# Performance work log

Hardware: AMD Instinct MI355X
Metric: run time of the kernel (lower is better)

Reference implementation:

```python
"""Hybrid decoder trunk: two post-norm (DeepNorm) layers, each a Griffin-style gated parallel merge of an S5 diagonal state-space branch and a sliding-window grouped-query attention branch (learned sinks, shared T5 relative-position bias), followed by a squared-ReLU MLP. Sixteen learned meta tokens are prepended before layer 0 and dropped at the end.

Inputs: x (BATCH, SEQ, D_MODEL) float32 plus parameters (per-layer tensors stacked on a leading DEPTH axis).
Output: (BATCH, SEQ, D_MODEL).
"""
import math
import jax, jax.numpy as jnp
from jax import lax

D_MODEL = 2048
BATCH = 4
SEQ = 4096
DEPTH = 2

N_META = 16
BLOCK = 128
WINDOW = 128
META_PAD = BLOCK - N_META
HEAD_DIM = 64
N_Q_HEADS = 16
N_KV_HEADS = 4
Q_PER_KV = N_Q_HEADS // N_KV_HEADS
ATTN_WIDTH = N_Q_HEADS * HEAD_DIM
KV_WIDTH = N_KV_HEADS * HEAD_DIM
SSM_WIDTH = D_MODEL // 2
SSM_GROUP = 16
SSM_GROUPS = SSM_WIDTH // SSM_GROUP
SSM_STATE = 64
DT_MIN = 1e-3
DT_MAX = 1e-1
D_FF = 4 * D_MODEL
N_BUCKETS = 32
MAX_DISTANCE = 128
DN_ALPHA = (2 * DEPTH) ** 0.25
DN_BETA = (8 * DEPTH) ** -0.25
LN_EPS = 1e-5
NEG_INF = -1e30
IN_WIDTH = ATTN_WIDTH + 2 * KV_WIDTH + SSM_WIDTH + 2 * D_MODEL
SPLITS = [ATTN_WIDTH, ATTN_WIDTH + KV_WIDTH, ATTN_WIDTH + 2 * KV_WIDTH,
          ATTN_WIDTH + 2 * KV_WIDTH + SSM_WIDTH]


def layer_norm(x, g, b):
    xf = x.astype(jnp.float32)
    mu = jnp.mean(xf, axis=-1, keepdims=True)
    xc = xf - mu
    var = jnp.mean(xc * xc, axis=-1, keepdims=True)
    y = xc * lax.rsqrt(var + LN_EPS) * g.astype(jnp.float32) + b.astype(jnp.float32)
    return y.astype(x.dtype)


def t5_bucket(dist):
    n = jnp.maximum(dist, 0)
    max_exact = N_BUCKETS // 2
    nf = jnp.maximum(n, 1).astype(jnp.float32)
    large = max_exact + (jnp.log(nf / max_exact) / math.log(MAX_DISTANCE / max_exact)
                         * (N_BUCKETS - max_exact)).astype(jnp.int32)
    large = jnp.minimum(large, N_BUCKETS - 1)
    return jnp.where(n < max_exact, n, large)


def band_layout(n_blocks):
    blk = jnp.arange(n_blocks, dtype=jnp.int32)[:, None]
    j = jnp.arange(BLOCK, dtype=jnp.int32)[None, :]
    q_pos = blk * BLOCK + j
    k_meta = jnp.broadcast_to(j, (n_blocks, BLOCK))
    k_prev = (blk - 1) * BLOCK + j
    k_pos = jnp.concatenate([k_meta, k_prev, q_pos], axis=1)
    dist = q_pos[:, :, None] - k_pos[:, None, :]
    kp = k_pos[:, None, :]
    is_meta_seg = (jnp.arange(3 * BLOCK) < BLOCK)[None, None, :]
    meta_ok = kp >= META_PAD
    real_ok = (kp >= BLOCK) & (dist < WINDOW)
    valid = (dist >= 0) & jnp.where(is_meta_seg, meta_ok, real_ok)
    return dist, valid


def sliding_window_attention(q, k, v, attn_bias, sinks):
    b, lp, _ = q.shape
    nb = lp // BLOCK
    q = q.reshape(b, nb, BLOCK, N_KV_HEADS, Q_PER_KV, HEAD_DIM)

    def bands(t):
        t = t.reshape(b, nb, BLOCK, N_KV_HEADS, HEAD_DIM)
        meta = jnp.broadcast_to(t[:, :1], t.shape)
        prev = jnp.pad(t[:, :-1], ((0, 0), (1, 0), (0, 0), (0, 0), (0, 0)))
        return jnp.concatenate([meta, prev, t], axis=2)

    kb, vb = bands(k), bands(v)
    s = jnp.einsum('bnqkgd,bnskd->bnkgqs', q, kb).astype(jnp.float32) * (HEAD_DIM ** -0.5) + attn_bias
    sink = sinks.astype(jnp.float32).reshape(1, 1, N_KV_HEADS, Q_PER_KV, 1, 1)
    m = jnp.maximum(jnp.max(s, axis=-1, keepdims=True), sink)
    p = jnp.exp(s - m)
    p = p / (jnp.sum(p, axis=-1, keepdims=True) + jnp.exp(sink - m))
    o = jnp.einsum('bnkgqs,bnskd->bnqkgd', p.astype(vb.dtype), vb)
    return o.reshape(b, lp, ATTN_WIDTH)


def s5_mixer(u, lam_re, lam_im, log_step, b_re, b_im, c_re, c_im, d_skip, w_glu):
    bsz, L, _ = u.shape
    uf = u.astype(jnp.float32).reshape(bsz, L, SSM_GROUPS, SSM_GROUP)
    lr, li = lam_re.astype(jnp.float32), lam_im.astype(jnp.float32)
    dt = jnp.exp(log_step.astype(jnp.float32))[:, None]
    decay = jnp.exp(lr * dt)
    ar, ai = decay * jnp.cos(li * dt), decay * jnp.sin(li * dt)
    den = lr * lr + li * li
    nr, ni = ar - 1.0, ai
    zr = (nr * lr + ni * li) / den
    zi = (ni * lr - nr * li) / den
    br_, bi_ = b_re.astype(jnp.float32), b_im.astype(jnp.float32)
    bbar_re = zr[..., None] * br_ - zi[..., None] * bi_
    bbar_im = zr[..., None] * bi_ + zi[..., None] * br_
    xr = jnp.einsum('blgp,gnp->blgn', uf, bbar_re)
    xi = jnp.einsum('blgp,gnp->blgn', uf, bbar_im)
    a_r = jnp.broadcast_to(ar, (1, L) + ar.shape)
    a_i = jnp.broadcast_to(ai, (1, L) + ai.shape)

    def combine(e1, e2):
        a1r, a1i, b1r, b1i = e1
        a2r, a2i, b2r, b2i = e2
        return (a1r * a2r - a1i * a2i,
                a1r * a2i + a1i * a2r,
                a2r * b1r - a2i * b1i + b2r,
                a2r * b1i + a2i * b1r + b2i)

    _, _, hr, hi = lax.associative_scan(combine, (a_r, a_i, xr, xi), axis=1)
    y = (jnp.einsum('blgn,gpn->blgp', hr, c_re.astype(jnp.float32))
         - jnp.einsum('blgn,gpn->blgp', hi, c_im.astype(jnp.float32))
         + d_skip.astype(jnp.float32) * uf)
    y = jax.nn.gelu(y.reshape(bsz, L, SSM_WIDTH))
    y = y * jax.nn.sigmoid(y @ w_glu.astype(jnp.float32))
    return y.astype(u.dtype)


def hybrid_layer(h, attn_bias, in_proj, gate_b, sinks, lam_re, lam_im, log_step, b_re, b_im,
                 c_re, c_im, d_skip, w_glu, w_attn_up, w_ssm_up, w_out, ln_mix_g, ln_mix_b,
                 w_mlp_up, w_mlp_down, ln_mlp_g, ln_mlp_b):
    z = h @ in_proj
    q, k, v, u, g = jnp.split(z, SPLITS, axis=-1)
    gates = jax.nn.sigmoid((g + gate_b).astype(jnp.float32)).astype(h.dtype)
    g_attn, g_ssm = jnp.split(gates, 2, axis=-1)
    pad = ((0, 0), (META_PAD, 0), (0, 0))
    y_attn = sliding_window_attention(jnp.pad(q, pad), jnp.pad(k, pad), jnp.pad(v, pad),
                                      attn_bias, sinks)[:, META_PAD:]
    y_ssm = s5_mixer(u, lam_re, lam_im, log_step, b_re, b_im, c_re, c_im, d_skip, w_glu)
    mixed = (g_attn * (y_attn @ w_attn_up) + g_ssm * (y_ssm @ w_ssm_up)) @ w_out
    h = layer_norm(DN_ALPHA * h + mixed, ln_mix_g, ln_mix_b)
    f = jnp.square(jax.nn.relu(h @ w_mlp_up)) @ w_mlp_down
    return layer_norm(DN_ALPHA * h + f, ln_mlp_g, ln_mlp_b)


def setup_inputs(seed: int = 0) -> dict:
    key = jax.random.key(seed)
    ks = jax.random.split(key, 32)
    f32 = jnp.float32

    def nrm(k, shape, scale):
        return jax.random.normal(k, shape, f32) * scale

    G, N, P = SSM_GROUPS, SSM_STATE, SSM_GROUP
    n_idx = jnp.arange(N, dtype=f32)
    return {
        'x': nrm(ks[0], (BATCH, SEQ, D_MODEL), 1.0),
        'meta_tokens': nrm(ks[1], (N_META, D_MODEL), 1.0),
        'ln_emb_g': 1.0 + nrm(ks[2], (D_MODEL,), 0.02),
        'ln_emb_b': nrm(ks[3], (D_MODEL,), 0.02),
        'rel_bias': nrm(ks[4], (N_BUCKETS, N_Q_HEADS), 0.5),
        'in_proj': nrm(ks[5], (DEPTH, D_MODEL, IN_WIDTH), D_MODEL ** -0.5),
        'gate_b': nrm(ks[6], (DEPTH, 2 * D_MODEL), 0.02),
        'attn_sinks': nrm(ks[7], (DEPTH, N_Q_HEADS), 0.5),
        'ssm_lambda_re': -0.5 + nrm(ks[8], (DEPTH, G, N), 0.01),
        'ssm_lambda_im': math.pi * n_idx + nrm(ks[9], (DEPTH, G, N), 0.01),
        'ssm_log_step': jax.random.uniform(ks[10], (DEPTH, G), f32, math.log(DT_MIN), math.log(DT_MAX)),
        'ssm_b_re': nrm(ks[11], (DEPTH, G, N, P), (2 * P) ** -0.5),
        'ssm_b_im': nrm(ks[12], (DEPTH, G, N, P), (2 * P) ** -0.5),
        'ssm_c_re': nrm(ks[13], (DEPTH, G, P, N), 0.5 ** 0.5),
        'ssm_c_im': nrm(ks[14], (DEPTH, G, P, N), 0.5 ** 0.5),
        'ssm_d': nrm(ks[15], (DEPTH, G, P), 0.5),
        'ssm_w_glu': nrm(ks[16], (DEPTH, SSM_WIDTH, SSM_WIDTH), SSM_WIDTH ** -0.5),
        'w_attn_up': nrm(ks[17], (DEPTH, ATTN_WIDTH, D_MODEL), ATTN_WIDTH ** -0.5),
        'w_ssm_up': nrm(ks[18], (DEPTH, SSM_WIDTH, D_MODEL), SSM_WIDTH ** -0.5),
        'w_out': nrm(ks[19], (DEPTH, D_MODEL, D_MODEL), DN_BETA * D_MODEL ** -0.5),
        'ln_mix_g': 1.0 + nrm(ks[20], (DEPTH, D_MODEL), 0.02),
        'ln_mix_b': nrm(ks[21], (DEPTH, D_MODEL), 0.02),
        'w_mlp_up': nrm(ks[22], (DEPTH, D_MODEL, D_FF), D_MODEL ** -0.5),
        'w_mlp_down': nrm(ks[23], (DEPTH, D_FF, D_MODEL), DN_BETA * D_FF ** -0.5),
        'ln_mlp_g': 1.0 + nrm(ks[24], (DEPTH, D_MODEL), 0.02),
        'ln_mlp_b': nrm(ks[25], (DEPTH, D_MODEL), 0.02),
    }


def reference(x, meta_tokens, ln_emb_g, ln_emb_b, rel_bias, in_proj, gate_b, attn_sinks,
              ssm_lambda_re, ssm_lambda_im, ssm_log_step, ssm_b_re, ssm_b_im, ssm_c_re, ssm_c_im,
              ssm_d, ssm_w_glu, w_attn_up, w_ssm_up, w_out, ln_mix_g, ln_mix_b,
              w_mlp_up, w_mlp_down, ln_mlp_g, ln_mlp_b):
    bsz, seq, _ = x.shape
    meta = jnp.broadcast_to(meta_tokens[None].astype(x.dtype), (bsz, N_META, D_MODEL))
    h = layer_norm(jnp.concatenate([meta, x], axis=1), ln_emb_g, ln_emb_b)

    n_blocks = (seq + BLOCK) // BLOCK
    dist, valid = band_layout(n_blocks)
    bias = rel_bias.astype(jnp.float32)[t5_bucket(dist)]
    bias = bias.transpose(0, 3, 1, 2).reshape(n_blocks, N_KV_HEADS, Q_PER_KV, BLOCK, 3 * BLOCK)
    attn_bias = jnp.where(valid[:, None, None], bias, NEG_INF)

    for l in range(DEPTH):
        h = hybrid_layer(h, attn_bias, in_proj[l], gate_b[l], attn_sinks[l],
                         ssm_lambda_re[l], ssm_lambda_im[l], ssm_log_step[l],
                         ssm_b_re[l], ssm_b_im[l], ssm_c_re[l], ssm_c_im[l], ssm_d[l],
                         ssm_w_glu[l], w_attn_up[l], w_ssm_up[l], w_out[l],
                         ln_mix_g[l], ln_mix_b[l], w_mlp_up[l], w_mlp_down[l],
                         ln_mlp_g[l], ln_mlp_b[l])
    return h[:, N_META:]
```

## Files before the change

kernel.hip:

```cpp
#include <hip/hip_runtime.h>
#include <hip/hip_cooperative_groups.h>
#include <cstdio>
namespace cg = cooperative_groups;

#define LAS __attribute__((address_space(3)))
typedef unsigned short bf16_t;
typedef short bf16x8 __attribute__((ext_vector_type(8)));
typedef float f32x4 __attribute__((ext_vector_type(4)));
typedef float f32x2 __attribute__((ext_vector_type(2)));
typedef unsigned u32x4 __attribute__((ext_vector_type(4)));
typedef unsigned u32x2 __attribute__((ext_vector_type(2)));

constexpr int D = 2048, NB = 4, SEQ = 4096, NMETA = 16;
constexpr int MSEQ = NB * SEQ;
constexpr int MROWS = MSEQ + NB * NMETA;
constexpr int MPAD = 16640;
constexpr int INW = 6656, DFF = 8192, AW = 1024, KVW = 256, SW = 1024;
constexpr float DN_ALPHA = 1.41421356237f;
constexpr float LOG2E = 1.44269504089f;

constexpr size_t OFF_H32 = 0;
constexpr size_t SZ_H32 = (size_t)MPAD * D * 4;
constexpr size_t OFF_HB = OFF_H32 + SZ_H32;
constexpr size_t SZ_HB = (size_t)MPAD * D * 2;
constexpr size_t OFF_POOL = OFF_HB + SZ_HB;
constexpr size_t SZ_POOL = (size_t)MPAD * DFF * 2;
constexpr size_t PO_Q = 0;
constexpr size_t PO_K = PO_Q + (size_t)MPAD * AW * 2;
constexpr size_t PO_V = PO_K + (size_t)MPAD * KVW * 2;
constexpr size_t PO_U = PO_V + (size_t)MPAD * KVW * 2;
constexpr size_t PO_G = PO_U + (size_t)MPAD * SW * 2;
constexpr size_t PO_YA = PO_G + (size_t)MPAD * 4096 * 2;
static_assert(PO_YA + (size_t)MPAD * AW * 2 <= SZ_POOL, "pool");
constexpr size_t OFF_WT = OFF_POOL + SZ_POOL;
constexpr size_t SZ_WT = (size_t)2 * D * DFF * 2;
constexpr size_t WA_IN = 0;
constexpr size_t WA_GLU = WA_IN + (size_t)INW * D * 2;
constexpr size_t WA_AU = WA_GLU + (size_t)SW * SW * 2;
constexpr size_t WA_SU = WA_AU + (size_t)AW * D * 2;
constexpr size_t WA_OUT = WA_SU + (size_t)SW * D * 2;
static_assert(WA_OUT + (size_t)D * D * 2 <= SZ_WT, "wt");
constexpr size_t WB_UP = 0;
constexpr size_t WB_DN = (size_t)D * DFF * 2;
constexpr size_t OFF_SC = OFF_WT + SZ_WT;
constexpr size_t SZ_SC = (size_t)NB * 64 * 32 * 64 * 8;
constexpr size_t WS_END = OFF_SC + SZ_SC;

constexpr int LDS_BYTES = 140864;
#ifndef ONLY
#define ONLY -1
#endif
#ifndef MASK
#define MASK 0xFFFF
#endif
#define EN(k) (((MASK) >> (k)) & 1)

struct Args { const float* in[26]; float* out; unsigned char* ws; int ph_lo, ph_hi; };

__device__ __forceinline__ unsigned cvt_pk_bf16(float lo, float hi) { unsigned r; asm volatile("v_cvt_pk_bf16_f32 %0, %1, %2" : "=v"(r) : "v"(lo), "v"(hi)); return r; }
__device__ __forceinline__ float bflo(unsigned w) { return __uint_as_float(w << 16); }
__device__ __forceinline__ float bfhi(unsigned w) { return __uint_as_float(w & 0xffff0000u); }
__device__ __forceinline__ float bf2f(bf16_t v) { return __uint_as_float(((unsigned)v) << 16); }
__device__ __forceinline__ float sigmoid_f(float x) { return __builtin_amdgcn_rcpf(1.0f + __builtin_amdgcn_exp2f(-x * LOG2E)); }
template <int CTRL> __device__ __forceinline__ float dpp_f(float v) { return __int_as_float(__builtin_amdgcn_update_dpp(0, __float_as_int(v), CTRL, 0xf, 0xf, true)); }
__device__ __forceinline__ float row16_max(float v) { v = fmaxf(v, dpp_f<0xB1>(v)); v = fmaxf(v, dpp_f<0x4E>(v)); v = fmaxf(v, dpp_f<0x141>(v)); v = fmaxf(v, dpp_f<0x140>(v)); return v; }
__device__ __forceinline__ float row16_sum(float v) { v += dpp_f<0xB1>(v); v += dpp_f<0x4E>(v); v += dpp_f<0x141>(v); v += dpp_f<0x140>(v); return v; }
__device__ __forceinline__ float wave_sum(float v) { for (int o = 32; o > 0; o >>= 1) v += __shfl_xor(v, o); return v; }
__device__ __forceinline__ int t5_bucket(int n) {
    if (n < 16) return n;
    return 16 + (n >= 19) + (n >= 21) + (n >= 24) + (n >= 27) + (n >= 31) + (n >= 35) + (n >= 40) + (n >= 46) + (n >= 52) + (n >= 59) + (n >= 67) + (n >= 77) + (n >= 87) + (n >= 99) + (n >= 113);
}

namespace pg8 {
constexpr int BM = 256, BK = 64, HALF = 128, HTB = HALF * BK * 2, STAGE_BYTES = 8 * HTB, NXCD = 8, WGM = 8;
__device__ __forceinline__ int lds_byte(int r, int c) { const int st = (r >> 4) * 2 + (c >> 5), rr = r & 15, cc = c & 31, ob = rr * 64 + cc * 2; return st * 1024 + (ob ^ (((ob >> 9) & 1) << 5)); }
__device__ __forceinline__ void stage_rc(int b, int& R, int& C) { const int st = b / 1024, sb = b % 1024, swz = sb ^ (((sb >> 9) & 1) << 5); R = (st >> 1) * 16 + swz / 64; C = (st & 1) * 32 + (swz % 64) / 2; }
__device__ __forceinline__ int perm32(int rho) { const int n = rho >> 4, i = rho & 15; return 8 * (i >> 2) + 4 * n + (i & 3); }
struct Unit { int pm, pn; };
struct Gemm { const bf16_t* A; const bf16_t* Bt; int M, N, K; };
struct StaticOrder {
    int nM, nN, nwg, G, c;
    __device__ void init(int M, int N, int G_, int c_) { nM = M / BM; nN = N / BM; nwg = nM * nN; G = G_; c = c_; }
    __device__ bool next(int i, Unit& u) const {
        const long L = (long)i * G + c; if (L >= nwg) return false;
        int wgid = (int)L; { const int q = nwg / NXCD, r = nwg % NXCD, xcd = wgid % NXCD, off = wgid / NXCD; wgid = (xcd < r ? xcd * (q + 1) : r * (q + 1) + (xcd - r) * q) + off; }
        const int nig = WGM * nN, gid = wgid / nig, fm = gid * WGM, gsz = (nM - fm) < WGM ? (nM - fm) : WGM;
        u.pm = fm + ((wgid % nig) % gsz); u.pn = (wgid % nig) / gsz; return true;
    }
};
template <class Epi>
__device__ __forceinline__ void gemm_phase(LAS unsigned char* lds, const Gemm g, const StaticOrder& S, const Epi& E, const int tid) {
    const int wid = __builtin_amdgcn_readfirstlane(tid >> 6), lane = tid & 63, wr = wid >> 2, wc = wid & 3, fr = lane & 15, fq = lane >> 4;
    const int K = g.K, nt = K / BK;
    unsigned voffA[2], voffB[2];
#pragma unroll
    for (int i = 0; i < 2; ++i) { int R, C; stage_rc(tid * 16 + i * 8192, R, C); const int Rb = E.perm() ? ((R & ~31) + perm32(R & 31)) : R;
        voffA[i] = (unsigned)(R * K + C) * 2u; voffB[i] = (unsigned)(Rb * K + C) * 2u; }
    const size_t kstep = (size_t)(BK * 2);
    const size_t hstep = (size_t)HALF * K * 2;
// ... 71 lines not shown
    if (wr == 0) PG8_BAR;
    PG8_BAR;
#undef PG8_SA
#undef PG8_SB
#undef PG8_STAGE
#undef PG8_LDA
#undef PG8_LDB
#undef PG8_MMA
#undef PG8_WAIT_V
#undef PG8_WAIT_L
#undef PG8_BAR
#undef PG8_SCHED
}

typedef f32x4 Acc[2][2][4][2];
struct EpiAll {
    int mode;
    bf16_t* O; int ldc; const bf16_t* X; int ldx; float* H;
    bf16_t *Q, *Kb, *Vb, *U, *G; const float* gb;
    __device__ __forceinline__ bool perm() const { return mode != 5; }
    __device__ __forceinline__ void operator()(const Acc& acc, const Unit& u, int wr, int wc, int fr, int fq) const {
        if (mode == 5) {
            const int row0 = u.pm * BM + wr * 64 + fr, col0 = u.pn * BM + wc * 32 + 4 * fq;
#pragma unroll
            for (int ai = 0; ai < 2; ++ai)
#pragma unroll
                for (int m = 0; m < 4; ++m) { float* rowp = H + (size_t)(row0 + ai * HALF + m * 16) * D + col0;
#pragma unroll
                    for (int bj = 0; bj < 2; ++bj)
#pragma unroll
                        for (int n = 0; n < 2; ++n) { f32x4* p = (f32x4*)(rowp + bj * HALF + n * 16); const f32x4 h = *p; *p = h * DN_ALPHA + acc[ai][bj][m][n]; } }
            return;
        }
        bf16_t* base = O; int ld = ldc, colt = u.pn * BM; bool gate = false;
        if (mode == 0) { const int pn = u.pn;
            if (pn < 4) { base = Q; ld = AW; colt = pn * 256; }
            else if (pn == 4) { base = Kb; ld = KVW; colt = 0; }
            else if (pn == 5) { base = Vb; ld = KVW; colt = 0; }
            else if (pn < 10) { base = U; ld = SW; colt = (pn - 6) * 256; }
            else { base = G; ld = 4096; colt = (pn - 10) * 256; gate = true; } }
        const int row0 = u.pm * BM + wr * 64 + fr, col0 = colt + wc * 32 + 8 * fq;
        f32x4 bv[2][2];
#pragma unroll
        for (int bj = 0; bj < 2; ++bj)
#pragma unroll
            for (int n = 0; n < 2; ++n) bv[bj][n] = gate ? *(const f32x4*)(gb + col0 + bj * HALF + 4 * n) : (f32x4){0.f, 0.f, 0.f, 0.f};
#pragma unroll
        for (int ai = 0; ai < 2; ++ai)
#pragma unroll
            for (int m = 0; m < 4; ++m) { const size_t r = (size_t)(row0 + ai * HALF + m * 16);
#pragma unroll
                for (int bj = 0; bj < 2; ++bj) { f32x4 v0 = acc[ai][bj][m][0] + bv[bj][0], v1 = acc[ai][bj][m][1] + bv[bj][1];
                    bf16_t* op = base + r * ld + col0 + bj * HALF;
                    if (mode == 0) {
                        if (gate) {
#pragma unroll
                            for (int j = 0; j < 4; ++j) { v0[j] = sigmoid_f(v0[j]); v1[j] = sigmoid_f(v1[j]); } }
                    } else if (mode == 4) {
#pragma unroll
                        for (int j = 0; j < 4; ++j) { const float a0 = fmaxf(v0[j], 0.f), a1 = fmaxf(v1[j], 0.f); v0[j] = a0 * a0; v1[j] = a1 * a1; }
                    } else {
                        const u32x4 xw = *(const u32x4*)(X + r * ldx + col0 + bj * HALF);
                        const f32x4 x0 = {bflo(xw.x), bfhi(xw.x), bflo(xw.y), bfhi(xw.y)}, x1 = {bflo(xw.z), bfhi(xw.z), bflo(xw.w), bfhi(xw.w)};
                        if (mode == 1) {
#pragma unroll
                            for (int j = 0; j < 4; ++j) { v0[j] = x0[j] * sigmoid_f(v0[j]); v1[j] = x1[j] * sigmoid_f(v1[j]); }
                        } else { v0 = v0 * x0; v1 = v1 * x1;
                            if (mode == 3) { const u32x4 ow = *(const u32x4*)op;
                                const f32x4 o0 = {bflo(ow.x), bfhi(ow.x), bflo(ow.y), bfhi(ow.y)}, o1 = {bflo(ow.z), bfhi(ow.z), bflo(ow.w), bfhi(ow.w)};
                                v0 = v0 + o0; v1 = v1 + o1; } }
                    }
                    u32x4 w; w.x = cvt_pk_bf16(v0[0], v0[1]); w.y = cvt_pk_bf16(v0[2], v0[3]); w.z = cvt_pk_bf16(v1[0], v1[1]); w.w = cvt_pk_bf16(v1[2], v1[3]);
                    *(u32x4*)op = w; } }
    }
};
}

template <int MODE>
__device__ __forceinline__ void ln_phase(const float* x, const float* meta, const float* gam, const float* bet, float* H32, bf16_t* HB, float* out, int wave, int lane, int bid) {
    const int gw = bid * 8 + wave, nw = gridDim.x * 8;
    const int nrows = (MODE == 2) ? MSEQ : MPAD;
    for (int r = gw; r < nrows; r += nw) {
        const float* src;
        if (MODE == 0) src = (r < MSEQ) ? x + (size_t)r * D : (r < MROWS ? meta + (size_t)((r - MSEQ) & 15) * D : nullptr);
        else src = H32 + (size_t)r * D;
        f32x4 v[8];
        if (src) {
#pragma unroll
            for (int i = 0; i < 8; ++i) v[i] = *(const f32x4*)(src + i * 256 + lane * 4);
            float s = 0.f;
#pragma unroll
            for (int i = 0; i < 8; ++i) s += (v[i][0] + v[i][1]) + (v[i][2] + v[i][3]);
            const float mu = wave_sum(s) * (1.0f / D);
            float q = 0.f;
#pragma unroll
            for (int i = 0; i < 8; ++i) { v[i] = v[i] - mu; q += (v[i][0] * v[i][0] + v[i][1] * v[i][1]) + (v[i][2] * v[i][2] + v[i][3] * v[i][3]); }
            const float rstd = 1.0f / sqrtf(wave_sum(q) * (1.0f / D) + 1e-5f);
#pragma unroll
            for (int i = 0; i < 8; ++i) { const f32x4 g4 = *(const f32x4*)(gam + i * 256 + lane * 4), b4 = *(const f32x4*)(bet + i * 256 + lane * 4); v[i] = v[i] * rstd * g4 + b4; }
        } else {
#pragma unroll
            for (int i = 0; i < 8; ++i) v[i] = (f32x4){0.f, 0.f, 0.f, 0.f};
        }
        if (MODE == 2) {
#pragma unroll
            for (int i = 0; i < 8; ++i) *(f32x4*)(out + (size_t)r * D + i * 256 + lane * 4) = v[i];
        } else {
#pragma unroll
            for (int i = 0; i < 8; ++i) { *(f32x4*)(H32 + (size_t)r * D + i * 256 + lane * 4) = v[i];
                u32x2 w; w.x = cvt_pk_bf16(v[i][0], v[i][1]); w.y = cvt_pk_bf16(v[i][2], v[i][3]); *(u32x2*)(HB + (size_t)r * D + i * 256 + lane * 4) = w; }
        }
    }
}

__device__ __forceinline__ void convert_wt(const float* W, bf16_t* Wt, int K, int N, LAS unsigned char* lds, int tid, int bid) {
    LAS float* T = (LAS float*)lds;
    const int tn = N / 64, ntile = tn * (K / 64);
    for (int t = bid; t < ntile; t += gridDim.x) {
        const int k0 = (t / tn) * 64, n0 = (t % tn) * 64;
#pragma unroll
        for (int i = 0; i < 2; ++i) { const int idx = tid + i * 512, row = idx >> 4, c4 = idx & 15;
            const f32x4 v = *(const f32x4*)(W + (size_t)(k0 + row) * N + n0 + c4 * 4);
            T[row * 65 + c4 * 4 + 0] = v[0]; T[row * 65 + c4 * 4 + 1] = v[1]; T[row * 65 + c4 * 4 + 2] = v[2]; T[row * 65 + c4 * 4 + 3] = v[3]; }
        __syncthreads();
        { const int n = tid >> 3, k8 = tid & 7; float f[8];
#pragma unroll
            for (int e = 0; e < 8; ++e) f[e] = T[(k8 * 8 + e) * 65 + n];
            u32x4 w; w.x = cvt_pk_bf16(f[0], f[1]); w.y = cvt_pk_bf16(f[2], f[3]); w.z = cvt_pk_bf16(f[4], f[5]); w.w = cvt_pk_bf16(f[6], f[7]);
            *(u32x4*)(Wt + (size_t)(n0 + n) * K + k0 + k8 * 8) = w; }
        __syncthreads();
    }
}
__device__ __forceinline__ void convert_group_a(const Args& a, int l, unsigned char* wt, LAS unsigned char* lds, int tid, int bid) {
    convert_wt(a.in[5] + (size_t)l * D * INW, (bf16_t*)(wt + WA_IN), D, INW, lds, tid, bid);
    convert_wt(a.in[16] + (size_t)l * SW * SW, (bf16_t*)(wt + WA_GLU), SW, SW, lds, tid, bid);
    convert_wt(a.in[17] + (size_t)l * AW * D, (bf16_t*)(wt + WA_AU), AW, D, lds, tid, bid);
    convert_wt(a.in[18] + (size_t)l * SW * D, (bf16_t*)(wt + WA_SU), SW, D, lds, tid, bid);
    convert_wt(a.in[19] + (size_t)l * D * D, (bf16_t*)(wt + WA_OUT), D, D, lds, tid, bid);
}
__device__ __forceinline__ void convert_group_b(const Args& a, int l, unsigned char* wt, LAS unsigned char* lds, int tid, int bid) {
    convert_wt(a.in[22] + (size_t)l * D * DFF, (bf16_t*)(wt + WB_UP), D, DFF, lds, tid, bid);
    convert_wt(a.in[23] + (size_t)l * DFF * D, (bf16_t*)(wt + WB_DN), DFF, D, lds, tid, bid);
}

constexpr int AT_KSTR = 72, AT_VSTR = 296, AT_PSTR = 232;
constexpr int AT_K_OFF = 0, AT_V_OFF = 288 * AT_KSTR * 2, AT_P_OFF = AT_V_OFF + 64 * AT_VSTR * 2, AT_T_OFF = AT_P_OFF + 8 * 16 * AT_PSTR * 2, AT_END = AT_T_OFF + 4 * 132 * 4;
static_assert(AT_END <= LDS_BYTES, "attn lds");

__device__ __forceinline__ void attn_phase(const bf16_t* Qb, const bf16_t* Kb, const bf16_t* Vb, bf16_t* YA, const float* rel_bias, const float* sinks,
                                           LAS unsigned char* lds, int tid, int wave, int lane, int bid) {
    LAS bf16_t* vt = (LAS bf16_t*)(lds + AT_V_OFF);
    LAS float* tab = (LAS float*)(lds + AT_T_OFF);
    const int fr = lane & 15, quad = lane >> 4;
    for (int it = bid; it < NB * 32 * 4; it += gridDim.x) {
        const int b = it >> 7, nb = (it >> 2) & 31, kh = it & 3;
        for (int c = tid; c < 272 * 8; c += 512) {
            const int kk = c >> 3, part = c & 7;
            int row; bool ok = true;
            if (kk < 16) row = MSEQ + b * 16 + kk;
            else if (kk < 144) { row = b * SEQ + nb * 128 - 128 + (kk - 16); ok = nb > 0; }
            else row = b * SEQ + nb * 128 + (kk - 144);
            const int lr = kk < 16 ? kk : kk + 16;
            u32x4 kv = {0u, 0u, 0u, 0u}, vv = {0u, 0u, 0u, 0u};
            if (ok) { kv = *(const u32x4*)(Kb + (size_t)row * KVW + kh * 64 + part * 8); vv = *(const u32x4*)(Vb + (size_t)row * KVW + kh * 64 + part * 8); }
            *(LAS u32x4*)(lds + AT_K_OFF + (lr * AT_KSTR + part * 8) * 2) = kv;
#pragma unroll
            for (int e = 0; e < 8; ++e) vt[(part * 8 + e) * AT_VSTR + lr] = (bf16_t)(vv[e >> 1] >> ((e & 1) * 16));
        }
        for (int c = tid; c < 1024; c += 512) vt[(c >> 4) * AT_VSTR + 16 + (c & 15)] = 0;
        for (int c = tid; c < 4 * 129; c += 512) { const int g = c / 129, dd = c - g * 129; tab[g * 132 + dd] = rel_bias[t5_bucket(dd) * 16 + kh * 4 + g]; }
        __syncthreads();
        {
            const int g = wave >> 1, half = wave & 1, h = kh * 4 + g;
            const float sink = sinks[h];
            LAS bf16_t* Pw = (LAS bf16_t*)(lds + AT_P_OFF + wave * 16 * AT_PSTR * 2);
            for (int c = lane; c < 256; c += 64) Pw[(c >> 4) * AT_PSTR + 16 + (c & 15)] = 0;
            for (int rt = 0; rt < 4; ++rt) {
                const int iq0 = half * 64 + rt * 16;
                const size_t qrow = (size_t)(b * SEQ + nb * 128 + iq0 + fr);
                const bf16x8 qf0 = *(const bf16x8*)(Qb + qrow * AW + h * 64 + quad * 8), qf1 = *(const bf16x8*)(Qb + qrow * AW + h * 64 + 32 + quad * 8);
                f32x4 s[13];
#pragma unroll
                for (int kt = 0; kt < 13; ++kt) {
                    const int krow = (kt == 0) ? 0 : 32 + 64 * half + (kt - 1) * 16;
                    const bf16x8 k0 = *(const LAS bf16x8*)(lds + AT_K_OFF + ((krow + fr) * AT_KSTR + quad * 8) * 2);
                    const bf16x8 k1 = *(const LAS bf16x8*)(lds + AT_K_OFF + ((krow + fr) * AT_KSTR + 32 + quad * 8) * 2);
                    f32x4 z = {0.f, 0.f, 0.f, 0.f};
                    z = __builtin_amdgcn_mfma_f32_16x16x32_bf16(qf0, k0, z, 0, 0, 0);
                    s[kt] = __builtin_amdgcn_mfma_f32_16x16x32_bf16(qf1, k1, z, 0, 0, 0);
                    if (kt & 1) __builtin_amdgcn_sched_barrier(0);
                }
                float mx[4] = {sink, sink, sink, sink};
#pragma unroll
                for (int kt = 0; kt < 13; ++kt)
#pragma unroll
                    for (int j = 0; j < 4; ++j) {
                        const int iq = iq0 + quad * 4 + j; float v;
                        if (kt == 0) { int dist = nb * 128 + iq + 16 - fr; dist = dist > 128 ? 128 : dist; v = s[kt][j] * 0.125f + tab[g * 132 + dist]; }
                        else { const int kkr = 64 * half + (kt - 1) * 16 + fr, dist = iq + 128 - kkr;
                            const bool valid = (dist >= 0) && (dist < 128) && (nb > 0 || kkr >= 128);
                            v = valid ? s[kt][j] * 0.125f + tab[g * 132 + (dist & 127)] : -1e30f; }
                        s[kt][j] = v; mx[j] = fmaxf(mx[j], v);
                    }
                float l[4];
#pragma unroll
                for (int j = 0; j < 4; ++j) { mx[j] = row16_max(mx[j]); l[j] = 0.f; }
#pragma unroll
                for (int kt = 0; kt < 13; ++kt) {
                    const int pcol = (kt == 0) ? fr : 32 + (kt - 1) * 16 + fr;
#pragma unroll
                    for (int j = 0; j < 4; ++j) { const float p = __builtin_amdgcn_exp2f((s[kt][j] - mx[j]) * LOG2E); l[j] += p;
                        Pw[(quad * 4 + j) * AT_PSTR + pcol] = (bf16_t)(cvt_pk_bf16(p, p) & 0xffffu); }
                }
#pragma unroll
                for (int j = 0; j < 4; ++j) { l[j] = row16_sum(l[j]) + __builtin_amdgcn_exp2f((sink - mx[j]) * LOG2E); l[j] = 1.0f / l[j]; }
                asm volatile("s_waitcnt lgkmcnt(0)" ::: "memory");
                f32x4 o[4];
#pragma unroll
                for (int dt = 0; dt < 4; ++dt) o[dt] = (f32x4){0.f, 0.f, 0.f, 0.f};
#pragma unroll
                for (int ks = 0; ks < 7; ++ks) {
                    const int cb = (ks == 0) ? 0 : 32 + 64 * half + (ks - 1) * 32;
                    const bf16x8 pf = *(const LAS bf16x8*)(Pw + fr * AT_PSTR + ks * 32 + quad * 8);
#pragma unroll
                    for (int dt = 0; dt < 4; ++dt) { const bf16x8 vf = *(const LAS bf16x8*)(vt + (dt * 16 + fr) * AT_VSTR + cb + quad * 8);
                        o[dt] = __builtin_amdgcn_mfma_f32_16x16x32_bf16(pf, vf, o[dt], 0, 0, 0); }
                    __builtin_amdgcn_sched_barrier(0);
                }
#pragma unroll
                for (int j = 0; j < 4; ++j) { const size_t orow = (size_t)(b * SEQ + nb * 128 + iq0 + quad * 4 + j);
#pragma unroll
                    for (int dt = 0; dt < 4; ++dt) { const float ov = o[dt][j] * l[j]; YA[orow * AW + h * 64 + dt * 16 + fr] = (bf16_t)(cvt_pk_bf16(ov, ov) & 0xffffu); } }
                asm volatile("s_waitcnt lgkmcnt(0)" ::: "memory");
            }
        }
        __syncthreads();
    }
    if (bid < NB) {
        const int b = bid;
        LAS float* sc = (LAS float*)lds + tid * 17;
        if (tid < 256) {
            const int h = tid >> 4, i = tid & 15, kh = h >> 2;
            const float sink = sinks[h];
            const bf16_t* qp = Qb + (size_t)(MSEQ + b * 16 + i) * AW + h * 64;
            float mx = sink;
            for (int m = 0; m <= i; ++m) {
                const bf16_t* kp = Kb + (size_t)(MSEQ + b * 16 + m) * KVW + kh * 64;
                float dot = 0.f;
                for (int d8 = 0; d8 < 8; ++d8) { const u32x4 qw = *(const u32x4*)(qp + d8 * 8), kw = *(const u32x4*)(kp + d8 * 8);
#pragma unroll
                    for (int e = 0; e < 4; ++e) dot += bflo(qw[e]) * bflo(kw[e]) + bfhi(qw[e]) * bfhi(kw[e]); }
                const float sv = dot * 0.125f + rel_bias[(i - m) * 16 + h];
                sc[m] = sv; mx = fmaxf(mx, sv);
            }
            float l = __builtin_amdgcn_exp2f((sink - mx) * LOG2E);
            for (int m = 0; m <= i; ++m) { const float p = __builtin_amdgcn_exp2f((sc[m] - mx) * LOG2E); sc[m] = p; l += p; }
            const float inv = 1.0f / l;
            for (int d8 = 0; d8 < 8; ++d8) {
                float o[8];
#pragma unroll
                for (int e = 0; e < 8; ++e) o[e] = 0.f;
                for (int m = 0; m <= i; ++m) { const float p = sc[m]; const u32x4 vw = *(const u32x4*)(Vb + (size_t)(MSEQ + b * 16 + m) * KVW + kh * 64 + d8 * 8);
#pragma unroll
                    for (int e = 0; e < 4; ++e) { o[2 * e] += p * bflo(vw[e]); o[2 * e + 1] += p * bfhi(vw[e]); } }
                u32x4 w; w.x = cvt_pk_bf16(o[0] * inv, o[1] * inv); w.y = cvt_pk_bf16(o[2] * inv, o[3] * inv); w.z = cvt_pk_bf16(o[4] * inv, o[5] * inv); w.w = cvt_pk_bf16(o[6] * inv, o[7] * inv);
                *(u32x4*)(YA + (size_t)(MSEQ + b * 16 + i) * AW + h * 64 + d8 * 8) = w;
            }
        }
        __syncthreads();
    }
}

__device__ __forceinline__ void sincos_acc(float x, float& sn, float& cs) {
    const float k = rintf(x * 0.636619772367581f);
    float r = fmaf(-k, 1.5703125f, x); r = fmaf(-k, 4.837512969970703125e-4f, r); r = fmaf(-k, 7.54978995489188216e-8f, r);
    const float r2 = r * r;
    const float sp = r + r * r2 * (-1.6666654611e-1f + r2 * (8.3321608736e-3f + r2 * (-1.9515295891e-4f)));
    const float cp = 1.0f - 0.5f * r2 + r2 * r2 * (4.166664568298827e-2f + r2 * (-1.388731625493765e-3f + r2 * 2.443315711809948e-5f));
    const int q = ((int)k) & 3;
    sn = (q == 0) ? sp : (q == 1) ? cp : (q == 2) ? -sp : -cp;
    cs = (q == 0) ? cp : (q == 1) ? -sp : (q == 2) ? -cp : sp;
}

template <int PASS>
__device__ __forceinline__ void ssm_phase(const Args& a, int l, const bf16_t* U, bf16_t* Y, f32x2* SC, LAS unsigned char* lds, int wave, int lane, int bid) {
    const float* lam_re = a.in[8] + l * 4096; const float* lam_im = a.in[9] + l * 4096; const float* lstep = a.in[10] + l * 64;
    const float* b_re = a.in[11] + (size_t)l * 65536; const float* b_im = a.in[12] + (size_t)l * 65536;
    const float* c_re = a.in[13] + (size_t)l * 65536; const float* c_im = a.in[14] + (size_t)l * 65536; const float* dsk = a.in[15] + l * 1024;
    constexpr int NCH = (PASS == 1) ? 31 : 32;
    const int fr = lane & 15, quad = lane >> 4;
    LAS unsigned char* Hw = lds + wave * (16 * 272);
    for (int id = bid * 8 + wave; id < NB * 64 * NCH; id += gridDim.x * 8) {
        const int g = id & 63, c = (id >> 6) % NCH, b = id / (64 * NCH);
        const float lr = lam_re[g * 64 + lane], li = lam_im[g * 64 + lane], dt = expf(lstep[g]);
        const float decay = expf(lr * dt); float sn, cs; sincos_acc(li * dt, sn, cs);
        const float ar = decay * cs, ai = decay * sn;
        const float den = lr * lr + li * li, nr = ar - 1.0f, ni = ai;
        const float zr = (nr * lr + ni * li) / den, zi = (ni * lr - nr * li) / den;
        float bre[16], bim[16];
#pragma unroll
        for (int p4 = 0; p4 < 4; ++p4) { const f32x4 br = *(const f32x4*)(b_re + (size_t)(g * 64 + lane) * 16 + p4 * 4), bi = *(const f32x4*)(b_im + (size_t)(g * 64 + lane) * 16 + p4 * 4);
#pragma unroll
            for (int e = 0; e < 4; ++e) { bre[p4 * 4 + e] = zr * br[e] - zi * bi[e]; bim[p4 * 4 + e] = zr * bi[e] + zi * br[e]; } }
        bf16x8 cf[4]; float dskp = 0.f;
        if (PASS == 2) {
#pragma unroll
            for (int ks = 0; ks < 4; ++ks) { const f32x4 cr = *(const f32x4*)(c_re + (size_t)(g * 16 + fr) * 64 + ks * 16 + quad * 4), ci = *(const f32x4*)(c_im + (size_t)(g * 16 + fr) * 64 + ks * 16 + quad * 4);
                u32x4 w; w.x = cvt_pk_bf16(cr[0], -ci[0]); w.y = cvt_pk_bf16(cr[1], -ci[1]); w.z = cvt_pk_bf16(cr[2], -ci[2]); w.w = cvt_pk_bf16(cr[3], -ci[3]);
                cf[ks] = __builtin_bit_cast(bf16x8, w); }
            dskp = dsk[g * 16 + fr];
        }
        float hr = 0.f, hi = 0.f;
        if (PASS == 2 && c > 0) {
            float pr = ar, pi = ai;
#pragma unroll
            for (int q = 0; q < 7; ++q) { const float t = pr * pr - pi * pi; pi = 2.0f * pr * pi; pr = t; }
            const f32x2* sc = SC + ((size_t)(b * 64 + g) * 32) * 64 + lane;
            const f32x2 s0 = sc[0]; hr = s0.x; hi = s0.y;
            for (int cc = 1; cc < c; ++cc) { const f32x2 sv = sc[cc * 64]; const float t = pr * hr - pi * hi + sv.x; hi = pr * hi + pi * hr + sv.y; hr = t; }
        }
        const int nblk = (c == 0) ? 9 : 8;
#define SSM_ROWBASE(k) ((c == 0) ? ((k) == 0 ? MSEQ + b * 16 : b * SEQ + ((k) - 1) * 16) : b * SEQ + c * 128 + (k) * 16)
        u32x4 v = *(const u32x4*)(U + (size_t)(SSM_ROWBASE(0) + ((lane & 31) >> 1)) * SW + g * 16 + (lane & 1) * 8);
        for (int k = 0; k < nblk; ++k) {
            const int rb = SSM_ROWBASE(k);
            u32x4 vn = v;
            if (k + 1 < nblk) vn = *(const u32x4*)(U + (size_t)(SSM_ROWBASE(k + 1) + ((lane & 31) >> 1)) * SW + g * 16 + (lane & 1) * 8);
#pragma unroll 2
            for (int tt = 0; tt < 16; ++tt) {
                unsigned w[8];
#pragma unroll
                for (int d = 0; d < 4; ++d) { w[d] = (unsigned)__builtin_amdgcn_readlane((int)v[d], 2 * tt); w[4 + d] = (unsigned)__builtin_amdgcn_readlane((int)v[d], 2 * tt + 1); }
                float xr = 0.f, xi = 0.f;
#pragma unroll
                for (int d = 0; d < 8; ++d) { const float u0 = bflo(w[d]), u1 = bfhi(w[d]);
                    xr = fmaf(bre[2 * d], u0, xr); xi = fmaf(bim[2 * d], u0, xi); xr = fmaf(bre[2 * d + 1], u1, xr); xi = fmaf(bim[2 * d + 1], u1, xi); }
                const float nhr = fmaf(ar, hr, fmaf(-ai, hi, xr)), nhi = fmaf(ar, hi, fmaf(ai, hr, xi));
                hr = nhr; hi = nhi;
                if (PASS == 2) *(LAS unsigned*)(Hw + tt * 272 + lane * 4) = cvt_pk_bf16(hr, hi);
            }
            if (PASS == 2) {
                asm volatile("s_waitcnt lgkmcnt(0)" ::: "memory");
                f32x4 acc = {0.f, 0.f, 0.f, 0.f};
#pragma unroll
                for (int ks = 0; ks < 4; ++ks) { const bf16x8 af = *(const LAS bf16x8*)(Hw + fr * 272 + ks * 64 + quad * 16); acc = __builtin_amdgcn_mfma_f32_16x16x32_bf16(af, cf[ks], acc, 0, 0, 0); }
#pragma unroll
                for (int j = 0; j < 4; ++j) { const size_t row = (size_t)(rb + quad * 4 + j);
                    const float uu = bf2f(U[row * SW + g * 16 + fr]);
                    const float y = acc[j] + dskp * uu;
                    const float z2 = 1.5957691216f * (y + 0.044715f * y * y * y);
                    const float gy = y * __builtin_amdgcn_rcpf(1.0f + __builtin_amdgcn_exp2f(-z2 * LOG2E));
                    Y[row * SW + g * 16 + fr] = (bf16_t)(cvt_pk_bf16(gy, gy) & 0xffffu); }
                asm volatile("s_waitcnt lgkmcnt(0)" ::: "memory");
            }
            v = vn;
        }
#undef SSM_ROWBASE
        if (PASS == 1) SC[((size_t)(b * 64 + g) * 32 + c) * 64 + lane] = (f32x2){hr, hi};
    }
}

constexpr int NPHASE = 1 + 2 * 11;
__global__ void __launch_bounds__(512, 2) fwd_kernel(Args a) {
    extern __shared__ __attribute__((aligned(16))) unsigned char lds_raw[];
    LAS unsigned char* lds = (LAS unsigned char*)lds_raw;
    cg::grid_group grid = cg::this_grid();
    for (int ph = a.ph_lo; ph < a.ph_hi; ++ph) {
        int tid = threadIdx.x, bid = blockIdx.x;
        asm volatile("" : "+v"(tid)); asm volatile("" : "+s"(bid));
        const int lane = tid & 63, wave = __builtin_amdgcn_readfirstlane(tid >> 6);
        unsigned char* ws = a.ws;
        float* H32 = (float*)(ws + OFF_H32);
        bf16_t* HB = (bf16_t*)(ws + OFF_HB);
        unsigned char* pool = ws + OFF_POOL;
        bf16_t* Qb = (bf16_t*)(pool + PO_Q); bf16_t* Kb = (bf16_t*)(pool + PO_K); bf16_t* Vb = (bf16_t*)(pool + PO_V); bf16_t* Ub = (bf16_t*)(pool + PO_U);
        bf16_t* Gb = (bf16_t*)(pool + PO_G); bf16_t* YA = (bf16_t*)(pool + PO_YA);
        bf16_t* YS = HB;
        bf16_t* YG = Ub;
        bf16_t* F1 = (bf16_t*)pool;
        unsigned char* wt = ws + OFF_WT;
        f32x2* SC = (f32x2*)(ws + OFF_SC);
        const int l = (ph - 1) / 11, kind = (ph == 0) ? -1 : (ph - 1) % 11;
        bool is_gemm = false; pg8::Gemm g{nullptr, nullptr, MPAD, 0, 0}; pg8::EpiAll E{};
        if (kind == 0 && EN(0)) { is_gemm = true; g = pg8::Gemm{HB, (const bf16_t*)(wt + WA_IN), MPAD, INW, D};
            E.mode = 0; E.Q = Qb; E.Kb = Kb; E.Vb = Vb; E.U = Ub; E.G = Gb; E.gb = a.in[6] + (size_t)l * 4096; }
        else if (kind == 3 && EN(3)) { is_gemm = true; g = pg8::Gemm{YS, (const bf16_t*)(wt + WA_GLU), MPAD, SW, SW}; E.mode = 1; E.O = YG; E.ldc = SW; E.X = YS; E.ldx = SW; }
        else if (kind == 4 && EN(4)) { is_gemm = true; g = pg8::Gemm{YA, (const bf16_t*)(wt + WA_AU), MPAD, D, AW}; E.mode = 2; E.O = HB; E.ldc = D; E.X = Gb; E.ldx = 4096; }
        else if (kind == 5 && EN(4)) { is_gemm = true; g = pg8::Gemm{YG, (const bf16_t*)(wt + WA_SU), MPAD, D, SW}; E.mode = 3; E.O = HB; E.ldc = D; E.X = Gb + 2048; E.ldx = 4096; }
        else if (kind == 6 && EN(5)) { is_gemm = true; g = pg8::Gemm{HB, (const bf16_t*)(wt + WA_OUT), MPAD, D, D}; E.mode = 5; E.H = H32; }
        else if (kind == 8 && EN(7)) { is_gemm = true; g = pg8::Gemm{HB, (const bf16_t*)(wt + WB_UP), MPAD, DFF, D}; E.mode = 4; E.O = F1; E.ldc = DFF; }
        else if (kind == 9 && EN(8)) { is_gemm = true; g = pg8::Gemm{F1, (const bf16_t*)(wt + WB_DN), MPAD, D, DFF}; E.mode = 5; E.H = H32; }
        if (is_gemm) {
            pg8::StaticOrder S; S.init(MPAD, g.N, (int)gridDim.x, bid);
            pg8::gemm_phase(lds, g, S, E, tid);
        } else if (ph == 0 && EN(10)) {
            ln_phase<0>(a.in[0], a.in[1], a.in[2], a.in[3], H32, HB, nullptr, wave, lane, bid);
            convert_group_a(a, 0, wt, lds, tid, bid);
        } else if (kind == 1 && EN(1)) {
            attn_phase(Qb, Kb, Vb, YA, a.in[4], a.in[7] + l * 16, lds, tid, wave, lane, bid);
            ssm_phase<1>(a, l, Ub, YS, SC, lds, wave, lane, bid);
        } else if (kind == 2 && EN(2)) {
            ssm_phase<2>(a, l, Ub, YS, SC, lds, wave, lane, bid);
        } else if (kind == 7 && EN(6)) {
            ln_phase<1>(nullptr, nullptr, a.in[20] + l * D, a.in[21] + l * D, H32, HB, nullptr, wave, lane, bid);
            convert_group_b(a, l, wt, lds, tid, bid);
        } else if (kind == 10 && EN(9)) {
            if (l == 0) { ln_phase<1>(nullptr, nullptr, a.in[24], a.in[25], H32, HB, nullptr, wave, lane, bid); convert_group_a(a, 1, wt, lds, tid, bid); }
            else ln_phase<2>(nullptr, nullptr, a.in[24] + D, a.in[25] + D, H32, HB, a.out, wave, lane, bid);
        }
        if (ph + 1 < a.ph_hi && kind != 4) grid.sync();
    }
}

extern "C" void kernel_launch(void* const* d_in, const int* in_sizes, int n_in, void* d_out, int out_size, void* d_ws, size_t ws_size, hipStream_t stream) {
    static int grid = 0;
    if (grid == 0) {
        if (n_in != 26 || ws_size < WS_END) { fprintf(stderr, "kernel_launch: need 26 inputs and %zu bytes of workspace (got %d, %zu)\n", (size_t)WS_END, n_in, ws_size); grid = -1; return; }
        int dev = 0, cus = 0, per_cu = 0;
        (void)hipGetDevice(&dev);
        (void)hipDeviceGetAttribute(&cus, hipDeviceAttributeMultiprocessorCount, dev);
        if (hipFuncSetAttribute((const void*)fwd_kernel, hipFuncAttributeMaxDynamicSharedMemorySize, LDS_BYTES) != hipSuccess) { fprintf(stderr, "kernel_launch: hipFuncSetAttribute failed\n"); grid = -1; return; }
        if (hipOccupancyMaxActiveBlocksPerMultiprocessor(&per_cu, (const void*)fwd_kernel, 512, LDS_BYTES) != hipSuccess || per_cu < 1) { fprintf(stderr, "kernel_launch: occupancy query says %d\n", per_cu); per_cu = 1; }
        (void)hipGetLastError();
        grid = cus;
    }
    if (grid < 0) return;
    Args a{};
    for (int i = 0; i < 26; ++i) a.in[i] = (const float*)d_in[i];
    a.out = (float*)d_out; a.ws = (unsigned char*)d_ws; a.ph_lo = 0; a.ph_hi = NPHASE;
    void* args[] = {&a};
    hipError_t e = hipLaunchCooperativeKernel((const void*)fwd_kernel, dim3(grid), dim3(512), args, LDS_BYTES, stream);
    if (e != hipSuccess) fprintf(stderr, "kernel_launch: cooperative launch failed: %s (grid %d)\n", hipGetErrorString(e), grid);
}
```

Baseline: 5.750 ms.

## Share meta-token rows across batch and rewrite weight conversion per wave

Meta-token rows are now stored and computed once rather than once per batch element. This works because they only attend to themselves and sit at the start of the SSM scan, so they come out the same for every batch element. The row count falls to MSEQ+16. The main GEMM tiles cover only MSEQ rows, and a new skinny MFMA kernel handles the 16 meta rows with a cross-wave reduction and the same epilogues. Weight transpose-conversion now runs per wave, using registers and strided global loads instead of an LDS tile with block barriers. The risks are the extra skinny-GEMM pass per GEMM phase and high register use in the 64-element convert loop.

```diff
diff --git a/kernel.hip b/kernel.hip
--- a/kernel.hip
+++ b/kernel.hip
@@ -13,8 +13,8 @@
 
 constexpr int D = 2048, NB = 4, SEQ = 4096, NMETA = 16;
 constexpr int MSEQ = NB * SEQ;
-constexpr int MROWS = MSEQ + NB * NMETA;
-constexpr int MPAD = 16640;
+constexpr int MROWS = MSEQ + NMETA;
+constexpr int MPAD = MROWS;
 constexpr int INW = 6656, DFF = 8192, AW = 1024, KVW = 256, SW = 1024;
 constexpr float DN_ALPHA = 1.41421356237f;
 constexpr float LOG2E = 1.44269504089f;
@@ -252,7 +252,7 @@
     const int nrows = (MODE == 2) ? MSEQ : MPAD;
     for (int r = gw; r < nrows; r += nw) {
         const float* src;
-        if (MODE == 0) src = (r < MSEQ) ? x + (size_t)r * D : (r < MROWS ? meta + (size_t)((r - MSEQ) & 15) * D : nullptr);
+        if (MODE == 0) src = (r < MSEQ) ? x + (size_t)r * D : meta + (size_t)(r - MSEQ) * D;
         else src = H32 + (size_t)r * D;
         f32x4 v[8];
         if (src) {
@@ -283,34 +283,30 @@
     }
 }
 
-__device__ __forceinline__ void convert_wt(const float* W, bf16_t* Wt, int K, int N, LAS unsigned char* lds, int tid, int bid) {
-    LAS float* T = (LAS float*)lds;
+__device__ __forceinline__ void convert_wt(const float* __restrict__ W, bf16_t* __restrict__ Wt, int K, int N, int wave, int lane, int bid) {
     const int tn = N / 64, ntile = tn * (K / 64);
-    for (int t = bid; t < ntile; t += gridDim.x) {
+    for (int t = bid * 8 + wave; t < ntile; t += gridDim.x * 8) {
         const int k0 = (t / tn) * 64, n0 = (t % tn) * 64;
-#pragma unroll
-        for (int i = 0; i < 2; ++i) { const int idx = tid + i * 512, row = idx >> 4, c4 = idx & 15;
-            const f32x4 v = *(const f32x4*)(W + (size_t)(k0 + row) * N + n0 + c4 * 4);
-            T[row * 65 + c4 * 4 + 0] = v[0]; T[row * 65 + c4 * 4 + 1] = v[1]; T[row * 65 + c4 * 4 + 2] = v[2]; T[row * 65 + c4 * 4 + 3] = v[3]; }
-        __syncthreads();
-        { const int n = tid >> 3, k8 = tid & 7; float f[8];
-#pragma unroll
-            for (int e = 0; e < 8; ++e) f[e] = T[(k8 * 8 + e) * 65 + n];
-            u32x4 w; w.x = cvt_pk_bf16(f[0], f[1]); w.y = cvt_pk_bf16(f[2], f[3]); w.z = cvt_pk_bf16(f[4], f[5]); w.w = cvt_pk_bf16(f[6], f[7]);
-            *(u32x4*)(Wt + (size_t)(n0 + n) * K + k0 + k8 * 8) = w; }
-        __syncthreads();
-    }
-}
-__device__ __forceinline__ void convert_group_a(const Args& a, int l, unsigned char* wt, LAS unsigned char* lds, int tid, int bid) {
-    convert_wt(a.in[5] + (size_t)l * D * INW, (bf16_t*)(wt + WA_IN), D, INW, lds, tid, bid);
-    convert_wt(a.in[16] + (size_t)l * SW * SW, (bf16_t*)(wt + WA_GLU), SW, SW, lds, tid, bid);
-    convert_wt(a.in[17] + (size_t)l * AW * D, (bf16_t*)(wt + WA_AU), AW, D, lds, tid, bid);
-    convert_wt(a.in[18] + (size_t)l * SW * D, (bf16_t*)(wt + WA_SU), SW, D, lds, tid, bid);
-    convert_wt(a.in[19] + (size_t)l * D * D, (bf16_t*)(wt + WA_OUT), D, D, lds, tid, bid);
-}
-__device__ __forceinline__ void convert_group_b(const Args& a, int l, unsigned char* wt, LAS unsigned char* lds, int tid, int bid) {
-    convert_wt(a.in[22] + (size_t)l * D * DFF, (bf16_t*)(wt + WB_UP), D, DFF, lds, tid, bid);
-    convert_wt(a.in[23] + (size_t)l * DFF * D, (bf16_t*)(wt + WB_DN), DFF, D, lds, tid, bid);
+        const float* src = W + (size_t)k0 * N + n0 + lane;
+        float f[64];
+#pragma unroll
+        for (int e = 0; e < 64; ++e) f[e] = src[(size_t)e * N];
+        bf16_t* dst = Wt + (size_t)(n0 + lane) * K + k0;
+#pragma unroll
+        for (int kg = 0; kg < 8; ++kg) { u32x4 w; w.x = cvt_pk_bf16(f[kg * 8 + 0], f[kg * 8 + 1]); w.y = cvt_pk_bf16(f[kg * 8 + 2], f[kg * 8 + 3]); w.z = cvt_pk_bf16(f[kg * 8 + 4], f[kg * 8 + 5]); w.w = cvt_pk_bf16(f[kg * 8 + 6], f[kg * 8 + 7]);
+            *(u32x4*)(dst + kg * 8) = w; }
+    }
+}
+__device__ __forceinline__ void convert_group_a(const Args& a, int l, unsigned char* wt, int wave, int lane, int bid) {
+    convert_wt(a.in[5] + (size_t)l * D * INW, (bf16_t*)(wt + WA_IN), D, INW, wave, lane, bid);
+    convert_wt(a.in[16] + (size_t)l * SW * SW, (bf16_t*)(wt + WA_GLU), SW, SW, wave, lane, bid);
+    convert_wt(a.in[17] + (size_t)l * AW * D, (bf16_t*)(wt + WA_AU), AW, D, wave, lane, bid);
+    convert_wt(a.in[18] + (size_t)l * SW * D, (bf16_t*)(wt + WA_SU), SW, D, wave, lane, bid);
+    convert_wt(a.in[19] + (size_t)l * D * D, (bf16_t*)(wt + WA_OUT), D, D, wave, lane, bid);
+}
+__device__ __forceinline__ void convert_group_b(const Args& a, int l, unsigned char* wt, int wave, int lane, int bid) {
+    convert_wt(a.in[22] + (size_t)l * D * DFF, (bf16_t*)(wt + WB_UP), D, DFF, wave, lane, bid);
+    convert_wt(a.in[23] + (size_t)l * DFF * D, (bf16_t*)(wt + WB_DN), DFF, D, wave, lane, bid);
 }
 
 constexpr int AT_KSTR = 72, AT_VSTR = 296, AT_PSTR = 232;
@@ -327,7 +323,7 @@
         for (int c = tid; c < 272 * 8; c += 512) {
             const int kk = c >> 3, part = c & 7;
             int row; bool ok = true;
-            if (kk < 16) row = MSEQ + b * 16 + kk;
+            if (kk < 16) row = MSEQ + kk;
             else if (kk < 144) { row = b * SEQ + nb * 128 - 128 + (kk - 16); ok = nb > 0; }
             else row = b * SEQ + nb * 128 + (kk - 144);
             const int lr = kk < 16 ? kk : kk + 16;
@@ -406,16 +402,15 @@
         }
         __syncthreads();
     }
-    if (bid < NB) {
-        const int b = bid;
+    if (bid == 0) {
         LAS float* sc = (LAS float*)lds + tid * 17;
         if (tid < 256) {
             const int h = tid >> 4, i = tid & 15, kh = h >> 2;
             const float sink = sinks[h];
-            const bf16_t* qp = Qb + (size_t)(MSEQ + b * 16 + i) * AW + h * 64;
+            const bf16_t* qp = Qb + (size_t)(MSEQ + i) * AW + h * 64;
             float mx = sink;
             for (int m = 0; m <= i; ++m) {
-                const bf16_t* kp = Kb + (size_t)(MSEQ + b * 16 + m) * KVW + kh * 64;
+                const bf16_t* kp = Kb + (size_t)(MSEQ + m) * KVW + kh * 64;
                 float dot = 0.f;
                 for (int d8 = 0; d8 < 8; ++d8) { const u32x4 qw = *(const u32x4*)(qp + d8 * 8), kw = *(const u32x4*)(kp + d8 * 8);
 #pragma unroll
@@ -430,11 +425,11 @@
                 float o[8];
 #pragma unroll
                 for (int e = 0; e < 8; ++e) o[e] = 0.f;
-                for (int m = 0; m <= i; ++m) { const float p = sc[m]; const u32x4 vw = *(const u32x4*)(Vb + (size_t)(MSEQ + b * 16 + m) * KVW + kh * 64 + d8 * 8);
+                for (int m = 0; m <= i; ++m) { const float p = sc[m]; const u32x4 vw = *(const u32x4*)(Vb + (size_t)(MSEQ + m) * KVW + kh * 64 + d8 * 8);
 #pragma unroll
                     for (int e = 0; e < 4; ++e) { o[2 * e] += p * bflo(vw[e]); o[2 * e + 1] += p * bfhi(vw[e]); } }
                 u32x4 w; w.x = cvt_pk_bf16(o[0] * inv, o[1] * inv); w.y = cvt_pk_bf16(o[2] * inv, o[3] * inv); w.z = cvt_pk_bf16(o[4] * inv, o[5] * inv); w.w = cvt_pk_bf16(o[6] * inv, o[7] * inv);
-                *(u32x4*)(YA + (size_t)(MSEQ + b * 16 + i) * AW + h * 64 + d8 * 8) = w;
+                *(u32x4*)(YA + (size_t)(MSEQ + i) * AW + h * 64 + d8 * 8) = w;
             }
         }
         __syncthreads();
@@ -490,7 +485,7 @@
             for (int cc = 1; cc < c; ++cc) { const f32x2 sv = sc[cc * 64]; const float t = pr * hr - pi * hi + sv.x; hi = pr * hi + pi * hr + sv.y; hr = t; }
         }
         const int nblk = (c == 0) ? 9 : 8;
-#define SSM_ROWBASE(k) ((c == 0) ? ((k) == 0 ? MSEQ + b * 16 : b * SEQ + ((k) - 1) * 16) : b * SEQ + c * 128 + (k) * 16)
+#define SSM_ROWBASE(k) ((c == 0) ? ((k) == 0 ? MSEQ : b * SEQ + ((k) - 1) * 16) : b * SEQ + c * 128 + (k) * 16)
         u32x4 v = *(const u32x4*)(U + (size_t)(SSM_ROWBASE(0) + ((lane & 31) >> 1)) * SW + g * 16 + (lane & 1) * 8);
         for (int k = 0; k < nblk; ++k) {
             const int rb = SSM_ROWBASE(k);
@@ -510,6 +505,7 @@
                 if (PASS == 2) *(LAS unsigned*)(Hw + tt * 272 + lane * 4) = cvt_pk_bf16(hr, hi);
             }
             if (PASS == 2) {
+                const bool wr_ok = (rb < MSEQ) || (b == 0);
                 asm volatile("s_waitcnt lgkmcnt(0)" ::: "memory");
                 f32x4 acc = {0.f, 0.f, 0.f, 0.f};
 #pragma unroll
@@ -520,13 +516,56 @@
                     const float y = acc[j] + dskp * uu;
                     const float z2 = 1.5957691216f * (y + 0.044715f * y * y * y);
                     const float gy = y * __builtin_amdgcn_rcpf(1.0f + __builtin_amdgcn_exp2f(-z2 * LOG2E));
-                    Y[row * SW + g * 16 + fr] = (bf16_t)(cvt_pk_bf16(gy, gy) & 0xffffu); }
+                    if (wr_ok) Y[row * SW + g * 16 + fr] = (bf16_t)(cvt_pk_bf16(gy, gy) & 0xffffu); }
                 asm volatile("s_waitcnt lgkmcnt(0)" ::: "memory");
             }
             v = vn;
         }
 #undef SSM_ROWBASE
         if (PASS == 1) SC[((size_t)(b * 64 + g) * 32 + c) * 64 + lane] = (f32x2){hr, hi};
+    }
+}
+
+__device__ __forceinline__ void skinny_gemm(const pg8::Gemm& g, const pg8::EpiAll& E, LAS unsigned char* lds, int tid, int wave, int lane, int bid) {
+    const int fr = lane & 15, quad = lane >> 4, K = g.K, kw = K >> 3;
+    LAS f32x4* red = (LAS f32x4*)lds;
+    for (int task = bid; task < (g.N >> 4); task += gridDim.x) {
+        const int n0 = task << 4;
+        const bf16_t* ap = g.A + (size_t)(MSEQ + fr) * K + wave * kw + quad * 8;
+        const bf16_t* bp = g.Bt + (size_t)(n0 + fr) * K + wave * kw + quad * 8;
+        f32x4 acc = {0.f, 0.f, 0.f, 0.f};
+#pragma unroll 4
+        for (int k = 0; k < kw; k += 32) { const bf16x8 af = *(const bf16x8*)(ap + k), bf = *(const bf16x8*)(bp + k); acc = __builtin_amdgcn_mfma_f32_16x16x32_bf16(af, bf, acc, 0, 0, 0); }
+        red[wave * 64 + lane] = acc;
+        __syncthreads();
+        if (wave == 0) {
+            f32x4 s = red[lane];
+#pragma unroll
+            for (int w = 1; w < 8; ++w) s = s + red[w * 64 + lane];
+            const int col = n0 + fr;
+#pragma unroll
+            for (int j = 0; j < 4; ++j) {
+                const size_t row = (size_t)(MSEQ + quad * 4 + j); float v = s[j];
+                if (E.mode == 5) { float* p = E.H + row * D + col; *p = *p * DN_ALPHA + v; }
+                else {
+                    bf16_t* op;
+                    if (E.mode == 0) {
+                        if (col < 1024) op = E.Q + row * AW + col;
+                        else if (col < 1280) op = E.Kb + row * KVW + (col - 1024);
+                        else if (col < 1536) op = E.Vb + row * KVW + (col - 1280);
+                        else if (col < 2560) op = E.U + row * SW + (col - 1536);
+                        else { op = E.G + row * 4096 + (col - 2560); v = sigmoid_f(v + E.gb[col - 2560]); }
+                    } else {
+                        op = E.O + row * E.ldc + col;
+                        if (E.mode == 4) { v = fmaxf(v, 0.f); v = v * v; }
+                        else { const float x = bf2f(E.X[row * E.ldx + col]);
+                            if (E.mode == 1) v = x * sigmoid_f(v); else { v = v * x; if (E.mode == 3) v += bf2f(*op); } }
+                    }
+                    *op = (bf16_t)(cvt_pk_bf16(v, v) & 0xffffu);
+                }
+            }
+        }
+        __syncthreads();
     }
 }
 
@@ -561,11 +600,12 @@
         else if (kind == 8 && EN(7)) { is_gemm = true; g = pg8::Gemm{HB, (const bf16_t*)(wt + WB_UP), MPAD, DFF, D}; E.mode = 4; E.O = F1; E.ldc = DFF; }
         else if (kind == 9 && EN(8)) { is_gemm = true; g = pg8::Gemm{F1, (const bf16_t*)(wt + WB_DN), MPAD, D, DFF}; E.mode = 5; E.H = H32; }
         if (is_gemm) {
-            pg8::StaticOrder S; S.init(MPAD, g.N, (int)gridDim.x, bid);
+            pg8::StaticOrder S; S.init(MSEQ, g.N, (int)gridDim.x, bid);
             pg8::gemm_phase(lds, g, S, E, tid);
+            skinny_gemm(g, E, lds, tid, wave, lane, bid);
         } else if (ph == 0 && EN(10)) {
             ln_phase<0>(a.in[0], a.in[1], a.in[2], a.in[3], H32, HB, nullptr, wave, lane, bid);
-            convert_group_a(a, 0, wt, lds, tid, bid);
+            convert_group_a(a, 0, wt, wave, lane, bid);
         } else if (kind == 1 && EN(1)) {
             attn_phase(Qb, Kb, Vb, YA, a.in[4], a.in[7] + l * 16, lds, tid, wave, lane, bid);
             ssm_phase<1>(a, l, Ub, YS, SC, lds, wave, lane, bid);
@@ -573,9 +613,9 @@
             ssm_phase<2>(a, l, Ub, YS, SC, lds, wave, lane, bid);
         } else if (kind == 7 && EN(6)) {
             ln_phase<1>(nullptr, nullptr, a.in[20] + l * D, a.in[21] + l * D, H32, HB, nullptr, wave, lane, bid);
-            convert_group_b(a, l, wt, lds, tid, bid);
+            convert_group_b(a, l, wt, wave, lane, bid);
         } else if (kind == 10 && EN(9)) {
-            if (l == 0) { ln_phase<1>(nullptr, nullptr, a.in[24], a.in[25], H32, HB, nullptr, wave, lane, bid); convert_group_a(a, 1, wt, lds, tid, bid); }
+            if (l == 0) { ln_phase<1>(nullptr, nullptr, a.in[24], a.in[25], H32, HB, nullptr, wave, lane, bid); convert_group_a(a, 1, wt, wave, lane, bid); }
             else ln_phase<2>(nullptr, nullptr, a.in[24] + D, a.in[25] + D, H32, HB, a.out, wave, lane, bid);
         }
         if (ph + 1 < a.ph_hi && kind != 4) grid.sync();
```

New measurement: 5.336 ms. 7.2% less time.
